# Performance work log

Hardware: AMD Instinct MI355X
Metric: run time of the kernel (lower is better)

The kernel has to match this reference:

```python
"""Two-layer hybrid streaming-encoder trunk.

Layer 0 (even): HGRN2 gated linear recurrence (mixer A) and Griffin RG-LRU (mixer B) run as
parallel head groups behind ONE combined input projection; each branch is Mamba-style widened
with its own SiLU gate path; the gated branch outputs are concatenated into ONE output projection.
Layer 1 (odd): Mamba-2 SSD mixer (grouped heads, causal depthwise conv on x/B/C, chunked scan,
SiLU gate + gated RMSNorm). Pre-RMSNorm before every layer, plain residual adds, final RMSNorm.
All mixers are causal per frame (hence chunk-causal with CHUNK = 64).

Input  x: (BATCH, SEQ, D_MODEL) float32
Output  : (BATCH, SEQ, D_MODEL) float32
"""
import jax, jax.numpy as jnp
from jax import lax
import numpy as np

D_MODEL = 4096
BATCH = 2
SEQ = 8192
DEPTH = 2

CHUNK = 64
EPS = 1e-6
CONV_W = 4
HG_DK = 128
HG_DV = 128
HG_HEADS = D_MODEL // HG_DK
HG_WIDTH = HG_HEADS * HG_DK
LRU_WIDTH = D_MODEL
LRU_BLOCK = 128
LRU_BLOCKS = LRU_WIDTH // LRU_BLOCK
LRU_C = 8.0
EVEN_IN = 4 * HG_WIDTH + 2 * LRU_WIDTH
EVEN_MIX = HG_WIDTH + LRU_WIDTH
SSD_INNER = 2 * D_MODEL
SSD_HEADDIM = 64
SSD_HEADS = SSD_INNER // SSD_HEADDIM
SSD_GROUPS = 8
SSD_HPG = SSD_HEADS // SSD_GROUPS
SSD_STATE = 128
SSD_CONV_DIM = SSD_INNER + 2 * SSD_GROUPS * SSD_STATE
ODD_IN = SSD_INNER + SSD_CONV_DIM + SSD_HEADS
N_EVEN = (DEPTH + 1) // 2
N_ODD = DEPTH // 2


def rmsnorm(x, w):
    xf = x.astype(jnp.float32)
    y = xf * lax.rsqrt(jnp.mean(xf * xf, axis=-1, keepdims=True) + EPS)
    return y * w.astype(jnp.float32)


def causal_conv(x, w, b):
    k_w = w.shape[0]
    s = x.shape[1]
    xp = jnp.pad(x, ((0, 0), (k_w - 1, 0), (0, 0)))
    out = b.astype(jnp.float32) + xp[:, 0:s] * w[0]
    for k in range(1, k_w):
        out = out + xp[:, k:k + s] * w[k]
    return out


def hgrn2(q_pre, f_pre, i_val, lb):
    bsz, s, _ = q_pre.shape
    n = s // CHUNK
    q = jax.nn.silu(q_pre.astype(jnp.float32))
    z = f_pre.astype(jnp.float32)
    lb = lb.astype(jnp.float32)
    logf = jnp.logaddexp(jnp.log(lb), jnp.log1p(-lb) + jax.nn.log_sigmoid(z))
    k = (1.0 - lb) * jax.nn.sigmoid(-z)

    def heads(t, d):
        return t.reshape(bsz, n, CHUNK, HG_HEADS, d).transpose(0, 3, 1, 2, 4)

    q, k, logf = heads(q, HG_DK), heads(k, HG_DK), heads(logf, HG_DK)
    v = heads(i_val.astype(jnp.float32), HG_DV)
    b = jnp.cumsum(logf, axis=3)
    ref = b[:, :, :, CHUNK // 2 - 1:CHUNK // 2]
    q_in = q * jnp.exp(b - ref)
    k_in = k * jnp.exp(ref - b)
    scores = jnp.einsum('bhnld,bhnsd->bhnls', q_in, k_in)
    causal = jnp.tril(jnp.ones((CHUNK, CHUNK), dtype=bool))
    scores = jnp.where(causal, scores, 0.0)
    o_intra = jnp.einsum('bhnls,bhnsv->bhnlv', scores, v)
    q_out = q * jnp.exp(b)
    k_st = k * jnp.exp(b[:, :, :, -1:] - b)
    g_last = jnp.exp(b[:, :, :, -1])

    def step(state, inp):
        qo, ks, vv, gl = inp
        o = jnp.einsum('bhld,bhdv->bhlv', qo, state)
        state = state * gl[..., None] + jnp.einsum('bhld,bhlv->bhdv', ks, vv)
        return state, o

    s0 = jnp.zeros((bsz, HG_HEADS, HG_DK, HG_DV), jnp.float32)
    xs = (jnp.moveaxis(q_out, 2, 0), jnp.moveaxis(k_st, 2, 0),
          jnp.moveaxis(v, 2, 0), jnp.moveaxis(g_last, 2, 0))
    _, o_inter = lax.scan(step, s0, xs)
    o = o_intra + jnp.moveaxis(o_inter, 0, 2)
    return o.transpose(0, 2, 3, 1, 4).reshape(bsz, s, HG_HEADS * HG_DV)


def _lin_combine(c1, c2):
    a1, b1 = c1
    a2, b2 = c2
    return a1 * a2, a2 * b1 + b2


def rglru(x, wa, ba, wx, bx, lam):
    bsz, s, _ = x.shape
    xf = x.astype(jnp.float32)
    xb = xf.reshape(bsz, s, LRU_BLOCKS, LRU_BLOCK)
    r = jax.nn.sigmoid(jnp.einsum('bsnj,njk->bsnk', xb, wa).reshape(bsz, s, LRU_WIDTH) + ba)
    ig = jax.nn.sigmoid(jnp.einsum('bsnj,njk->bsnk', xb, wx).reshape(bsz, s, LRU_WIDTH) + bx)
    log_a = -LRU_C * r * jax.nn.softplus(-lam.astype(jnp.float32))
    a = jnp.exp(log_a)
    u = jnp.sqrt(-jnp.expm1(2.0 * log_a)) * (ig * xf)
    _, h = lax.associative_scan(_lin_combine, (a, u), axis=1)
    return h


def ssd(x, dt, a_log, bm, cm, d_skip):
    bsz, s = x.shape[:2]
    n = s // CHUNK
    a = -jnp.exp(a_log.astype(jnp.float32))
    adt = (dt * a).reshape(bsz, n, CHUNK, SSD_GROUPS, SSD_HPG)
    cs = jnp.cumsum(adt, axis=2)
    xg = x.reshape(bsz, n, CHUNK, SSD_GROUPS, SSD_HPG, SSD_HEADDIM)
    xdt = xg * dt.reshape(bsz, n, CHUNK, SSD_GROUPS, SSD_HPG)[..., None]
    bc = bm.reshape(bsz, n, CHUNK, SSD_GROUPS, SSD_STATE)
    cc = cm.reshape(bsz, n, CHUNK, SSD_GROUPS, SSD_STATE)
    seg = cs[:, :, :, None] - cs[:, :, None, :]
    causal = jnp.tril(jnp.ones((CHUNK, CHUNK), dtype=bool))[:, :, None, None]
    decay = jnp.exp(jnp.where(causal, seg, -jnp.inf))
    cb = jnp.einsum('bnlgk,bnmgk->bnlmg', cc, bc)
    y_diag = jnp.einsum('bnlmgh,bnmghp->bnlghp', cb[..., None] * decay, xdt)
    dec_out = jnp.exp(cs)
    dec_st = jnp.exp(cs[:, :, -1:] - cs)
    g_last = jnp.exp(cs[:, :, -1])

    def step(state, inp):
        c_c, b_c, x_c, d_o, d_s, g_l = inp
        y = jnp.einsum('blgk,bghpk,blgh->blghp', c_c, state, d_o)
        state = state * g_l[..., None, None] + jnp.einsum('blgk,blgh,blghp->bghpk', b_c, d_s, x_c)
        return state, y

    s0 = jnp.zeros((bsz, SSD_GROUPS, SSD_HPG, SSD_HEADDIM, SSD_STATE), jnp.float32)
    xs = tuple(jnp.moveaxis(t, 1, 0) for t in (cc, bc, xdt, dec_out, dec_st, g_last))
    _, y_off = lax.scan(step, s0, xs)
    y = y_diag + jnp.moveaxis(y_off, 0, 1)
    y = y + xg * d_skip.reshape(SSD_GROUPS, SSD_HPG)[..., None]
    return y.reshape(bsz, s, SSD_INNER)


def even_layer(h, w_in, lb, a_norm_w, conv_w, conv_b, wa, ba, wx, bx, lam, w_out):
    proj = (h @ w_in).astype(jnp.float32)
    w = HG_WIDTH
    q = proj[..., 0:w]
    f = proj[..., w:2 * w]
    iv = proj[..., 2 * w:3 * w]
    g_a = proj[..., 3 * w:4 * w]
    x_b = proj[..., 4 * w:4 * w + LRU_WIDTH]
    g_b = proj[..., 4 * w + LRU_WIDTH:]
    o_a = rmsnorm(hgrn2(q, f, iv, lb), a_norm_w) * jax.nn.silu(g_a)
    o_b = rglru(causal_conv(x_b, conv_w, conv_b), wa, ba, wx, bx, lam) * jax.nn.silu(g_b)
    mix = jnp.concatenate([o_a, o_b], axis=-1).astype(h.dtype)
    return mix @ w_out


def odd_layer(h, w_in, conv_w, conv_b, dt_bias, a_log, d_skip, norm_w, w_out):
    bsz, s, _ = h.shape
    proj = (h @ w_in).astype(jnp.float32)
    z = proj[..., 0:SSD_INNER]
    xbc = proj[..., SSD_INNER:SSD_INNER + SSD_CONV_DIM]
    dt = proj[..., SSD_INNER + SSD_CONV_DIM:]
    xbc = jax.nn.silu(causal_conv(xbc, conv_w, conv_b))
    gk = SSD_GROUPS * SSD_STATE
    xs = xbc[..., 0:SSD_INNER].reshape(bsz, s, SSD_HEADS, SSD_HEADDIM)
    bm = xbc[..., SSD_INNER:SSD_INNER + gk].reshape(bsz, s, SSD_GROUPS, SSD_STATE)
    cm = xbc[..., SSD_INNER + gk:].reshape(bsz, s, SSD_GROUPS, SSD_STATE)
    dt = jax.nn.softplus(dt + dt_bias.astype(jnp.float32))
    y = ssd(xs, dt, a_log, bm, cm, d_skip.astype(jnp.float32))
    y = rmsnorm(y * jax.nn.silu(z), norm_w).astype(h.dtype)
    return y @ w_out


def setup_inputs(seed: int = 0) -> dict:
    key = jax.random.key(seed)
    ks = jax.random.split(key, 24)
    f32 = jnp.float32

    def nrm(k, shape, scale):
        return jax.random.normal(k, shape, f32) * scale

    x = jax.random.normal(ks[0], (BATCH, SEQ, D_MODEL), f32)
    norm_w = 1.0 + nrm(ks[1], (DEPTH, D_MODEL), 0.01)
    final_norm_w = 1.0 + nrm(ks[2], (D_MODEL,), 0.01)
    e_w_in = nrm(ks[3], (N_EVEN, D_MODEL, EVEN_IN), D_MODEL ** -0.5)
    lb_logits = nrm(ks[4], (DEPTH + 1, HG_WIDTH), 0.1)
    e_a_norm_w = 1.0 + nrm(ks[5], (N_EVEN, HG_WIDTH), 0.01)
    e_conv_w = nrm(ks[6], (N_EVEN, CONV_W, LRU_WIDTH), CONV_W ** -0.5)
    e_conv_b = nrm(ks[7], (N_EVEN, LRU_WIDTH), 0.01)
    e_wa = nrm(ks[8], (N_EVEN, LRU_BLOCKS, LRU_BLOCK, LRU_BLOCK), LRU_BLOCK ** -0.5)
    e_ba = nrm(ks[9], (N_EVEN, LRU_WIDTH), 0.01)
    e_wx = nrm(ks[10], (N_EVEN, LRU_BLOCKS, LRU_BLOCK, LRU_BLOCK), LRU_BLOCK ** -0.5)
    e_bx = nrm(ks[11], (N_EVEN, LRU_WIDTH), 0.01)
    a_pow = jax.random.uniform(ks[12], (N_EVEN, LRU_WIDTH), f32, 0.9, 0.999)
    a0 = a_pow ** (1.0 / LRU_C)
    e_lambda = jnp.log(a0) - jnp.log1p(-a0)
    e_w_out = nrm(ks[13], (N_EVEN, EVEN_MIX, D_MODEL), EVEN_MIX ** -0.5)
    o_w_in = nrm(ks[14], (N_ODD, D_MODEL, ODD_IN), D_MODEL ** -0.5)
    o_conv_w = nrm(ks[15], (N_ODD, CONV_W, SSD_CONV_DIM), CONV_W ** -0.5)
    o_conv_b = nrm(ks[16], (N_ODD, SSD_CONV_DIM), 0.01)
    dt0 = jnp.exp(jax.random.uniform(ks[17], (N_ODD, SSD_HEADS), f32, np.log(1e-3), np.log(1e-1)))
    o_dt_bias = dt0 + jnp.log(-jnp.expm1(-dt0))
    o_a_log = jnp.log(jax.random.uniform(ks[18], (N_ODD, SSD_HEADS), f32, 1.0, 16.0))
    o_d = 1.0 + nrm(ks[19], (N_ODD, SSD_HEADS), 0.1)
    o_norm_w = 1.0 + nrm(ks[20], (N_ODD, SSD_INNER), 0.01)
    o_w_out = nrm(ks[21], (N_ODD, SSD_INNER, D_MODEL), SSD_INNER ** -0.5)
    return {"x": x, "norm_w": norm_w, "e_w_in": e_w_in, "lb_logits": lb_logits,
            "e_a_norm_w": e_a_norm_w, "e_conv_w": e_conv_w, "e_conv_b": e_conv_b,
            "e_wa": e_wa, "e_ba": e_ba, "e_wx": e_wx, "e_bx": e_bx, "e_lambda": e_lambda,
            "e_w_out": e_w_out, "o_w_in": o_w_in, "o_conv_w": o_conv_w, "o_conv_b": o_conv_b,
            "o_dt_bias": o_dt_bias, "o_a_log": o_a_log, "o_d": o_d, "o_norm_w": o_norm_w,
            "o_w_out": o_w_out, "final_norm_w": final_norm_w}


def reference(x, norm_w, e_w_in, lb_logits, e_a_norm_w, e_conv_w, e_conv_b, e_wa, e_ba,
              e_wx, e_bx, e_lambda, e_w_out, o_w_in, o_conv_w, o_conv_b, o_dt_bias,
              o_a_log, o_d, o_norm_w, o_w_out, final_norm_w):
    lb_all = jnp.cumsum(jax.nn.softmax(lb_logits.astype(jnp.float32), axis=0), axis=0)
    h = x
    for l in range(DEPTH):
        hn = rmsnorm(h, norm_w[l]).astype(x.dtype)
        j = l // 2
        if l % 2 == 0:
            out = even_layer(hn, e_w_in[j], lb_all[l], e_a_norm_w[j], e_conv_w[j], e_conv_b[j],
                             e_wa[j], e_ba[j], e_wx[j], e_bx[j], e_lambda[j], e_w_out[j])
        else:
            out = odd_layer(hn, o_w_in[j], o_conv_w[j], o_conv_b[j], o_dt_bias[j], o_a_log[j],
                            o_d[j], o_norm_w[j], o_w_out[j])
        h = h + out.astype(x.dtype)
    return rmsnorm(h, final_norm_w).astype(x.dtype)
```

## Files before the change

kernel.hip:

```cpp
#include <hip/hip_runtime.h>
#include <cstdio>
#include <cstdint>

#ifndef MODE_MULTI
#define MODE_MULTI 0
#endif
#ifndef NAIVE_MIX0
#define NAIVE_MIX0 0
#endif
#ifndef NAIVE_MIX1
#define NAIVE_MIX1 0
#endif

#ifndef PROBE_REP
#define PROBE_REP 0
#endif

#ifndef PROBE_VAR
#define PROBE_VAR 0
#endif
#define GAS __attribute__((address_space(1)))
#define LAS __attribute__((address_space(3)))
#define DI __device__ __forceinline__
typedef unsigned short bf16;
// ... 540 lines not shown
    for (int jj = 0; jj < 4; ++jj) { u32x4 lo, hi;
        lo.x = pk2(v[0][jj], v[1][jj]); lo.y = pk2(v[2][jj], v[3][jj]); lo.z = pk2(v[4][jj], v[5][jj]); lo.w = pk2(v[6][jj], v[7][jj]);
        hi.x = pk2(v[8][jj], v[9][jj]); hi.y = pk2(v[10][jj], v[11][jj]); hi.z = pk2(v[12][jj], v[13][jj]); hi.w = pk2(v[14][jj], v[15][jj]);
        LAS uchar* p = scr + (4 * c16 + jj) * TSTR + q * 32; *(LAS u32x4*)p = lo; *(LAS u32x4*)(p + 16) = hi; }
    asm volatile("s_waitcnt lgkmcnt(0)" ::: "memory");
    const int c = lane & 7, nr = lane >> 3;
#pragma unroll
    for (int r = 0; r < 8; ++r) { const int n = nr + 8 * r;
        *(u32x4*)(WT + (size_t)(n0 + n) * K + k0 + 8 * c) = *(const LAS u32x4*)(scr + n * TSTR + c * 16); }
    asm volatile("s_waitcnt lgkmcnt(0)" ::: "memory");
}
DI void rms_row_to_bf16(const float* xrow, const float* w, bf16* orow, int lane) {
    const f32x4* xr = (const f32x4*)xrow + lane; const f32x4* wr = (const f32x4*)w + lane;
    f32x4 v[16]; float s = 0.f;
#pragma unroll
    for (int j = 0; j < 16; ++j) { v[j] = xr[64 * j]; s += (v[j].x * v[j].x + v[j].y * v[j].y) + (v[j].z * v[j].z + v[j].w * v[j].w); }
    const float rstd = __builtin_amdgcn_rsqf(wave_sum(s) * (1.f / 4096.f) + EPS);
    u32x2* o8 = (u32x2*)orow + lane;
#pragma unroll
    for (int j = 0; j < 16; ++j) { const f32x4 ww = wr[64 * j]; u32x2 p; p.x = pk2(v[j].x * rstd * ww.x, v[j].y * rstd * ww.y); p.y = pk2(v[j].z * rstd * ww.z, v[j].w * rstd * ww.w); o8[64 * j] = p; }
}
struct P0Args { const float* x; const float* norm_w; const float* e_w_in; const float* e_w_out; const float* o_w_in; const float* o_w_out; bf16 *W1, *W2, *W3, *W4, *HN; };
DI void p0_prologue(Frame& F, const P0Args& a) {
    LAS uchar* scr = F.lds + F.wave * 16384;
    const int gw = F.vcu * 8 + F.wave, NGW = F.G * 8;
    constexpr int I1 = (D / 64) * (N1 / 64);
    for (int it = gw; it < I1; it += NGW) p0_transpose_item(a.e_w_in, D, N1, a.W1, scr, it, F.lane);
    { u32x4* z = (u32x4*)(a.W3 + (size_t)N3 * D); const int nz = (N3P - N3) * D / 8; const u32x4 zero = {0u, 0u, 0u, 0u};
      for (int i = gw * 64 + F.lane; i < nz; i += NGW * 64) z[i] = zero; }
    for (int m = gw; m < M; m += NGW) rms_row_to_bf16(a.x + (size_t)m * D, a.norm_w, a.HN + (size_t)m * D, F.lane);
}
DI void p7_final(Frame& F, const bf16* in, float* out, const float* ssq, const float* fw) {
    const int gw = F.vcu * 8 + F.wave, NGW = F.G * 8;
    for (int m = gw; m < M; m += NGW) {
        const float rstd = __builtin_amdgcn_rsqf(ssq[m] * (1.f / 4096.f) + EPS);
        const u32x4* xr = (const u32x4*)(in + (size_t)m * D) + F.lane; f32x4* orow = (f32x4*)(out + (size_t)m * D) + 2 * F.lane; const f32x4* wr = (const f32x4*)fw + 2 * F.lane;
#pragma unroll
        for (int j = 0; j < 8; ++j) { const u32x4 w = xr[64 * j]; const f32x4 w0 = wr[128 * j], w1 = wr[128 * j + 1];
            orow[128 * j] = (f32x4){bflo(w.x), bfhi(w.x), bflo(w.y), bfhi(w.y)} * rstd * w0;
            orow[128 * j + 1] = (f32x4){bflo(w.z), bfhi(w.z), bflo(w.w), bfhi(w.w)} * rstd * w1; }
    }
}
template <int KSTEPS> DI f32x4 mma_tile(f32x4 acc, const LAS uchar* P, int sp, int p0, const LAS uchar* Q, int sq, int q0, int fr, int fq) {
    bf16x8 a[KSTEPS], b[KSTEPS];
#pragma unroll
    for (int ks = 0; ks < KSTEPS; ++ks) { a[ks] = *(const LAS bf16x8*)(P + (p0 + fr) * sp + ks * 64 + fq * 16); b[ks] = *(const LAS bf16x8*)(Q + (q0 + fr) * sq + ks * 64 + fq * 16); }
#pragma unroll
    for (int ks = 0; ks < KSTEPS; ++ks) acc = __builtin_amdgcn_mfma_f32_16x16x32_bf16(a[ks], b[ks], acc, 0, 0, 0);
    return acc;
}
constexpr int S128 = 288, S64 = 160;

struct Mix0Args { bf16* proj; const float* lb_logits; const float* a_norm_w; const float* conv_w; const float* conv_b; const float* wa; const float* ba; const float* wx; const float* bx; const float* lam; float* ssq_a; bf16* outp; int out_ld, oa_col, ob_col;
                  bf16* Pg; bf16* KSTg; float* GLg; int dummy; CvJob cv; };

DI void hgrn2_prep_all(Frame& F, const Mix0Args& a) {
    const int tid = F.tid, w = F.wave, lane = F.lane, fr = lane & 15, fq = lane >> 4;
    constexpr int PIMG = 2 * 64 * S128 + 128 * S64 + 4096;
    const int c2 = tid & 63, rg = tid >> 6;
    unsigned qr[8], fr_[8];
#define HP_LOAD(U_) do { const int h_ = (U_) & 31, n_ = ((U_) >> 5) & 127, b_ = (U_) >> 12; const size_t r_ = (size_t)b_ * SEQ + (size_t)n_ * 64 + 8 * rg; \
        _Pragma("unroll") for (int i = 0; i < 8; ++i) { qr[i] = *(const unsigned*)(a.proj + C_Q + h_ * 128 + 2 * c2 + (r_ + i) * N1); fr_[i] = *(const unsigned*)(a.proj + C_F + h_ * 128 + 2 * c2 + (r_ + i) * N1); } } while (0)
    if (F.vcu < 8192) HP_LOAD(F.vcu);
    float lb[2] = {0.f, 0.f}, oml[2] = {1.f, 1.f}; int h_prev = -1;
    int par = 0;
    for (int U = F.vcu; U < 8192; U += F.G, par ^= 1) {
    const int h = U & 31, n = (U >> 5) & 127, b = U >> 12;
    LAS uchar* QIN = F.lds + par * PIMG; LAS uchar* KIN = QIN + 64 * S128; LAS uchar* KST = KIN + 64 * S128; LAS float* TOT = (LAS float*)(KST + 128 * S64);
    if (h != h_prev) {
#pragma unroll
        for (int j = 0; j < 2; ++j) { const int col = h * 128 + 2 * c2 + j; const float l0 = a.lb_logits[col], l1 = a.lb_logits[4096 + col], l2 = a.lb_logits[8192 + col];
            const float mx = fmaxf(l0, fmaxf(l1, l2)); const float e0 = __expf(l0 - mx), e1 = __expf(l1 - mx), e2 = __expf(l2 - mx); lb[j] = e0 / (e0 + e1 + e2); oml[j] = 1.0f - lb[j]; }
        h_prev = h; }
    const size_t row0 = (size_t)b * SEQ + (size_t)n * 64;
    bf16* qcol = a.proj + C_Q + h * 128 + 2 * c2;
    unsigned qc[8], fc[8];
#pragma unroll
    for (int i = 0; i < 8; ++i) { qc[i] = qr[i]; fc[i] = fr_[i]; }
    if (U + F.G < 8192) HP_LOAD(U + F.G);
    float cum[2] = {0.f, 0.f}, cumv[8][2], kkv[8][2];
#pragma unroll
    for (int i = 0; i < 8; ++i)
#pragma unroll
        for (int j = 0; j < 2; ++j) { const float z = j ? bfhi(fc[i]) : bflo(fc[i]); const float e = fexp2(-LOG2E * z), sg = frcp(1.0f + e);
            const float fg = lb[j] + oml[j] * sg; cum[j] += flog2(fg); cumv[i][j] = cum[j]; kkv[i][j] = oml[j] * (1.0f - sg); }
    *(LAS f32x2*)(TOT + rg * 128 + 2 * c2) = (f32x2){cum[0], cum[1]};
    LDS_BAR();
    float off[2] = {0.f, 0.f}, ref[2] = {0.f, 0.f}, bl[2] = {0.f, 0.f};
#pragma unroll
    for (int g = 0; g < 8; ++g) { const f32x2 t = *(const LAS f32x2*)(TOT + g * 128 + 2 * c2);
        if (g < rg) { off[0] += t.x; off[1] += t.y; } if (g < 4) { ref[0] += t.x; ref[1] += t.y; } bl[0] += t.x; bl[1] += t.y; }
    float eref[2], ebl[2];
#pragma unroll
    for (int j = 0; j < 2; ++j) { eref[j] = fexp2(ref[j]); ebl[j] = fexp2(bl[j] - ref[j]); }
    const size_t T = ((size_t)(b * 32 + h)) * 128 + n;
    if (rg == 0) *(f32x2*)(a.GLg + T * 128 + 2 * c2) = (f32x2){fexp2(bl[0]), fexp2(bl[1])};
    float ksv[2][8];
#pragma unroll
    for (int i = 0; i < 8; ++i) { float qi[2], ki[2], qo[2];
#pragma unroll
        for (int j = 0; j < 2; ++j) { const float q = j ? bfhi(qc[i]) : bflo(qc[i]); const float qs = fsilu(q);
            const float e1 = fexp2(off[j] + cumv[i][j] - ref[j]), e2 = frcp(e1);
            qi[j] = qs * e1; ki[j] = kkv[i][j] * e2; qo[j] = qi[j] * eref[j]; ksv[j][i] = ki[j] * ebl[j]; }
        const int l = 8 * rg + i;
        *(LAS unsigned*)(QIN + l * S128 + c2 * 4) = pk2(qi[0], qi[1]);
        *(LAS unsigned*)(KIN + l * S128 + c2 * 4) = pk2(ki[0], ki[1]);
        if (!a.dummy) *(unsigned*)(qcol + (row0 + l) * N1) = pk2(qo[0], qo[1]); }
#pragma unroll
    for (int j = 0; j < 2; ++j) { u32x4 p; p.x = pk2(ksv[j][0], ksv[j][1]); p.y = pk2(ksv[j][2], ksv[j][3]); p.z = pk2(ksv[j][4], ksv[j][5]); p.w = pk2(ksv[j][6], ksv[j][7]);
        *(LAS u32x4*)(KST + (2 * c2 + j) * S64 + rg * 16) = p; }
    LDS_BAR();
#pragma unroll
    for (int i = 0; i < 2; ++i) { const int c = tid + 512 * i; *(u32x4*)(a.KSTg + T * 8192 + (size_t)c * 8) = *(const LAS u32x4*)(KST + (c >> 3) * S64 + (c & 7) * 16); }
    { const int l0_ = 16 * (w & 3);
#pragma unroll
      for (int t = 0; t < 2; ++t) { const int s0 = 16 * ((w >> 2) * 2 + t);
          f32x4 sc = (f32x4){0.f, 0.f, 0.f, 0.f};
          if (s0 <= l0_ + 15) sc = mma_tile<4>(sc, KIN, S128, s0, QIN, S128, l0_, fr, fq);
          const int l = l0_ + fr, s = s0 + 4 * fq;
          u32x2 p; p.x = pk2(s <= l ? sc[0] : 0.f, s + 1 <= l ? sc[1] : 0.f); p.y = pk2(s + 2 <= l ? sc[2] : 0.f, s + 3 <= l ? sc[3] : 0.f);
          *(u32x2*)(a.Pg + T * 4096 + (size_t)l * 64 + s) = p; } }
    }
#undef HP_LOAD
    LDS_BAR();
}

DI void hgrn2_scan_unit(Frame& F, const Mix0Args& a, int u) {
    const int tid = F.tid, w = F.wave, lane = F.lane, fr = lane & 15, fq = lane >> 4;
    const int b = u >> 7, h = (u >> 2) & 31, vs = u & 3;
    constexpr int O_PM = 0, O_KST = O_PM + 64 * S64, O_QOUT = O_KST + 128 * S64, O_VT = O_QOUT + 64 * S128, O_GL = O_VT + 32 * S64, IMG = O_GL + 512;
    LAS uchar* IMG0 = F.lds; LAS uchar* STB0 = IMG0 + 2 * IMG;
    const int ltile = w & 3, jtile = w >> 2, l0_ = 16 * ltile, v0_ = 16 * jtile;
    const f32x4 anw = *(const f32x4*)(a.a_norm_w + h * 128 + vs * 32 + v0_ + 4 * fq);
    const int vv = tid & 31, lg = tid >> 5;
    for (int i = tid; i < 32 * S128 / 16; i += 512) ((LAS u32x4*)STB0)[i] = (u32x4){0u, 0u, 0u, 0u};
    f32x4 st[2] = {(f32x4){0.f, 0.f, 0.f, 0.f}, (f32x4){0.f, 0.f, 0.f, 0.f}};
    const size_t rowbase = (size_t)b * SEQ;
    const bf16* qocol = a.proj + C_Q + h * 128;
    const bf16* vcol = a.proj + C_I + h * 128 + vs * 32 + vv;
    const bf16* gacol = a.proj + C_GA + h * 128 + vs * 32 + v0_ + 4 * fq;
    bf16* oacol = a.outp + a.oa_col + h * 128 + vs * 32 + v0_ + 4 * fq;
    const size_t Tb = ((size_t)(b * 32 + h)) * 128;
    u32x4 pr, kr[2], qr[2]; unsigned vr[4]; u32x2 gar; f32x4 glr;
#define HS_LOAD(n_) do { const long r0_ = (long)rowbase + (long)(n_) * 64; const size_t T_ = Tb + (n_); \
        pr = *(const u32x4*)(a.Pg + T_ * 4096 + (size_t)tid * 8); \
        _Pragma("unroll") for (int i = 0; i < 2; ++i) { const int c_ = tid + 512 * i; kr[i] = *(const u32x4*)(a.KSTg + T_ * 8192 + (size_t)c_ * 8); \
            qr[i] = *(const u32x4*)(qocol + (size_t)(r0_ + (c_ >> 4)) * N1 + (c_ & 15) * 8); } \
        _Pragma("unroll") for (int i = 0; i < 4; ++i) vr[i] = *(const unsigned short*)(vcol + (size_t)(r0_ + 4 * lg + i) * N1); \
        gar = *(const u32x2*)(gacol + (size_t)(r0_ + l0_ + fr) * N1); \
        glr = *(const f32x4*)(a.GLg + T_ * 128 + (tid & 31) * 4); } while (0)
#define HS_STAGE(img_) do { LAS uchar* I_ = (img_); \
        *(LAS u32x4*)(I_ + O_PM + (tid >> 3) * S64 + (tid & 7) * 16) = pr; \
        _Pragma("unroll") for (int i = 0; i < 2; ++i) { const int c = tid + 512 * i; \
            *(LAS u32x4*)(I_ + O_KST + (c >> 3) * S64 + (c & 7) * 16) = kr[i]; \
            *(LAS u32x4*)(I_ + O_QOUT + (c >> 4) * S128 + (c & 15) * 16) = qr[i]; } \
        { u32x2 p_; p_.x = vr[0] | (vr[1] << 16); p_.y = vr[2] | (vr[3] << 16); *(LAS u32x2*)(I_ + O_VT + vv * S64 + lg * 8) = p_; } \
        if (tid < 32) *(LAS f32x4*)(I_ + O_GL + tid * 16) = glr; } while (0)
    HS_LOAD(0);
    HS_STAGE(IMG0);
    u32x2 ga_cur = gar;
    HS_LOAD(1);
    LDS_BAR();
    u32x2 p_d = {0u, 0u}; float ss_d = 0.f;
    for (int n = 0; n < NCH; ++n) {
        const size_t row0 = rowbase + (size_t)n * 64;
        LAS uchar* Ic = IMG0 + (n & 1) * IMG; LAS uchar* In = IMG0 + ((n + 1) & 1) * IMG;
        LAS uchar* STBc = STB0 + (n & 1) * 32 * S128; LAS uchar* STBn = STB0 + ((n + 1) & 1) * 32 * S128;
        const u32x2 ga_next = gar;
        if (n + 1 < NCH) HS_STAGE(In);
        asm volatile("" : "+v"(pr), "+v"(kr[0]), "+v"(kr[1]), "+v"(qr[0]), "+v"(qr[1]), "+v"(vr[0]), "+v"(vr[1]), "+v"(vr[2]), "+v"(vr[3]), "+v"(gar), "+v"(glr) :: "memory");
        if (n > 0) { if (fq == 0) unsafeAtomicAdd(a.ssq_a + row0 - 64 + l0_ + fr, ss_d); *(u32x2*)(oacol + (row0 - 64 + l0_ + fr) * a.out_ld) = p_d; }
        if (n + 2 < NCH) HS_LOAD(n + 2);
        { bf16x8 qf[4], sf[4], pf[2], kf[2], v2[2][2]; f32x4 g4;
#pragma unroll
          for (int ks = 0; ks < 4; ++ks) { qf[ks] = *(const LAS bf16x8*)(Ic + O_QOUT + (l0_ + fr) * S128 + ks * 64 + fq * 16); sf[ks] = *(const LAS bf16x8*)(STBc + (v0_ + fr) * S128 + ks * 64 + fq * 16); }
#pragma unroll
          for (int ks = 0; ks < 2; ++ks) { pf[ks] = *(const LAS bf16x8*)(Ic + O_PM + (l0_ + fr) * S64 + ks * 64 + fq * 16); kf[ks] = *(const LAS bf16x8*)(Ic + O_KST + (16 * w + fr) * S64 + ks * 64 + fq * 16);
#pragma unroll
              for (int vt = 0; vt < 2; ++vt) v2[vt][ks] = *(const LAS bf16x8*)(Ic + O_VT + (16 * vt + fr) * S64 + ks * 64 + fq * 16); }
          g4 = *(const LAS f32x4*)(Ic + O_GL + (16 * w + 4 * fq) * 4);
          f32x4 oacc = (f32x4){0.f, 0.f, 0.f, 0.f};
#pragma unroll
          for (int ks = 0; ks < 4; ++ks) oacc = __builtin_amdgcn_mfma_f32_16x16x32_bf16(sf[ks], qf[ks], oacc, 0, 0, 0);
#pragma unroll
          for (int ks = 0; ks < 2; ++ks) oacc = __builtin_amdgcn_mfma_f32_16x16x32_bf16(jtile ? v2[1][ks] : v2[0][ks], pf[ks], oacc, 0, 0, 0);
#pragma unroll
          for (int vt = 0; vt < 2; ++vt) { st[vt] = st[vt] * g4;
#pragma unroll
              for (int ks = 0; ks < 2; ++ks) st[vt] = __builtin_amdgcn_mfma_f32_16x16x32_bf16(kf[ks], v2[vt][ks], st[vt], 0, 0, 0);
              u32x2 p; p.x = pk2(st[vt][0], st[vt][1]); p.y = pk2(st[vt][2], st[vt][3]);
              *(LAS u32x2*)(STBn + (16 * vt + fr) * S128 + (16 * w + 4 * fq) * 2) = p; }
          float ss = (oacc[0] * oacc[0] + oacc[1] * oacc[1]) + (oacc[2] * oacc[2] + oacc[3] * oacc[3]);
          ss_d = fq_sum(ss);
          const float g0 = bflo(ga_cur.x), g1 = bfhi(ga_cur.x), g2 = bflo(ga_cur.y), g3 = bfhi(ga_cur.y);
          p_d.x = pk2(oacc[0] * anw[0] * fsilu(g0), oacc[1] * anw[1] * fsilu(g1)); p_d.y = pk2(oacc[2] * anw[2] * fsilu(g2), oacc[3] * anw[3] * fsilu(g3)); }
        ga_cur = ga_next;
        LDS_BAR();
    }
    { const size_t rl = rowbase + (size_t)(NCH - 1) * 64 + l0_ + fr; if (fq == 0) unsafeAtomicAdd(a.ssq_a + rl, ss_d); *(u32x2*)(oacol + rl * a.out_ld) = p_d; }
#undef HS_LOAD
#undef HS_STAGE
}

DI void rglru_scan_unit(Frame& F, const Mix0Args& a, int u) {
    const int tid = F.tid, w = F.wave, lane = F.lane, fr = lane & 15, fq = lane >> 4;
    const int b = u >> 7, nb = (u >> 2) & 31, qq = u & 3, cb = nb * 128;
    LAS uchar* XC0 = F.lds; LAS uchar* WAT = XC0 + 2 * 64 * S128; LAS uchar* WXT = WAT + 32 * S128;
    LAS float* SEG0 = (LAS float*)(WXT + 32 * S128); LAS float* HPREV = SEG0 + 2 * 1024;
    LAS uchar* CVS = F.lds + 65536 + w * 9216;
    const int gw = F.vcu * 8 + w, NGW = F.G * 8; const bool cv_on = (u == F.vcu);
    f32x4 cvv[16];
#pragma unroll
    for (int i = 0; i < 16; ++i) cvv[i] = (f32x4){0.f, 0.f, 0.f, 0.f};
    { const int j = tid & 31, kg = tid >> 5; float wv[8], xv[8];
#pragma unroll
      for (int i = 0; i < 8; ++i) { const size_t o = ((size_t)(nb * 128 + 8 * kg + i)) * 128 + qq * 32 + j; wv[i] = a.wa[o]; xv[i] = a.wx[o]; }
      u32x4 p; p.x = pk2(wv[0], wv[1]); p.y = pk2(wv[2], wv[3]); p.z = pk2(wv[4], wv[5]); p.w = pk2(wv[6], wv[7]); *(LAS u32x4*)(WAT + j * S128 + kg * 16) = p;
      p.x = pk2(xv[0], xv[1]); p.y = pk2(xv[2], xv[3]); p.z = pk2(xv[4], xv[5]); p.w = pk2(xv[6], xv[7]); *(LAS u32x4*)(WXT + j * S128 + kg * 16) = p; }
    if (tid < 64) HPREV[tid] = 0.f;
    const int c2 = tid & 63, rg = tid >> 6;
    float cw[4][2], cbs[2];
#pragma unroll
    for (int j = 0; j < 2; ++j) { const int ch = cb + 2 * c2 + j; cbs[j] = a.conv_b[ch];
#pragma unroll
        for (int k = 0; k < 4; ++k) cw[k][j] = a.conv_w[k * 4096 + ch]; }
    const int ltile = w & 3, jtile = w >> 2, l0_ = 16 * ltile, jj = 16 * jtile + fr, co = cb + qq * 32 + jj;
    const float bav = a.ba[co], bxv = a.bx[co], sp8l2 = 8.0f * LOG2E * log1pf(__expf(-a.lam[co]));
    const size_t rowbase = (size_t)b * SEQ;
    const bf16* xcol = a.proj + C_XB + cb + 2 * c2;
    const bf16* gbcol = a.proj + C_GB + co; bf16* obcol = a.outp + a.ob_col + co;
    unsigned xr[11], gbr[4];
#define RG_LOAD(n_) do { const long r0_ = (long)rowbase + (long)(n_) * 64; \
        _Pragma("unroll") for (int i = 0; i < 11; ++i) xr[i] = ((n_) == 0 && 8 * rg - 3 + i < 0) ? 0u : *(const unsigned*)(xcol + (size_t)(r0_ + 8 * rg - 3 + i) * N1); \
        _Pragma("unroll") for (int i = 0; i < 4; ++i) gbr[i] = *(const unsigned short*)(gbcol + (size_t)(r0_ + l0_ + 4 * fq + i) * N1); } while (0)
#define RG_STAGE(xc_) do { LAS uchar* X_ = (xc_); \
        _Pragma("unroll") for (int i = 0; i < 8; ++i) { f32x2 s2 = (f32x2){cbs[0], cbs[1]}; \
            _Pragma("unroll") for (int k = 0; k < 4; ++k) s2 += (f32x2){cw[k][0], cw[k][1]} * (f32x2){bflo(xr[i + k]), bfhi(xr[i + k])}; \
            *(LAS unsigned*)(X_ + (8 * rg + i) * S128 + c2 * 4) = pk2(s2.x, s2.y); } } while (0)
    RG_LOAD(0);
    RG_STAGE(XC0);
    unsigned gb_cur[4];
#pragma unroll
    for (int i = 0; i < 4; ++i) gb_cur[i] = gbr[i];
    RG_LOAD(1);
    LDS_BAR();
    for (int n = 0; n < NCH; ++n) {
        const size_t row0 = rowbase + (size_t)n * 64;
        LAS uchar* XCc = XC0 + (n & 1) * 64 * S128; LAS uchar* XCn = XC0 + ((n + 1) & 1) * 64 * S128;
        LAS float* SEGA = SEG0 + (n & 1) * 1024; LAS float* SEGH = SEGA + 512;
        unsigned gb_next[4];
#pragma unroll
        for (int i = 0; i < 4; ++i) gb_next[i] = gbr[i];
        if (n + 1 < NCH) RG_STAGE(XCn);
        if (n + 2 < NCH) RG_LOAD(n + 2);
        if (cv_on && (n & 3) == 0) { const int idx = (n >> 2) * NGW + gw; if (idx < CV_NIT) cv_issue(a.cv, idx, lane, cvv); }
// ... 312 lines not shown
            xs[tid] = s / (1.0f + expf(-s)); }
        const float xx = bf2f(a.proj[rowi * N3P + C_DT + h]) + dtb; const float dt = xx > 20.f ? xx : log1pf(expf(xx)); const float da = expf(dt * A);
        __syncthreads();
#pragma unroll
        for (int i = 0; i < 32; ++i) { S[i] = S[i] * da + dt * xs[pg * 32 + i] * Bv; float y = Cv * S[i];
#pragma unroll
            for (int off = 1; off < 64; off <<= 1) y += __shfl_xor(y, off);
            if (lane == 0) red[wv][i] = y; }
        __syncthreads();
        if (tid < 64) { const int p = tid; const float y = red[(p >> 5) * 2][p & 31] + red[(p >> 5) * 2 + 1][p & 31] + Dh * xs[p];
            bf16* zp = a.proj + rowi * N3P + C_Z + h * 64 + p; const float z = bf2f(*zp); const float yy = y * (z / (1.0f + expf(-z)));
            float ss = yy * yy;
#pragma unroll
            for (int off = 1; off < 64; off <<= 1) ss += __shfl_xor(ss, off);
            if (p == 0) unsafeAtomicAdd(a.ssq_y + rowi, ss);
            *zp = (bf16)(pk2(yy, 0.f) & 0xffffu); }
        __syncthreads();
    }
}
#endif
struct Args { const float* in[22]; float* out; unsigned char* ws; int ph_lo, ph_hi, dummy, pad; };
constexpr int NPHASE = 10;
__global__ void __launch_bounds__(512, 2) fwd(Args args) {
    extern __shared__ __attribute__((aligned(16))) unsigned char lds[];
    Frame F;
    F.lds = (LAS uchar*)lds;
    F.MISC = (volatile LAS unsigned*)(F.lds + MISC_OFF);
    F.tid = threadIdx.x; F.lane = F.tid & 63; F.wave = __builtin_amdgcn_readfirstlane(F.tid >> 6);
    F.G = gridDim.x; { const int bx = blockIdx.x; F.vcu = (F.G % 8 == 0) ? (bx % 8) * (F.G / 8) + bx / 8 : bx; }
    unsigned char* ws = args.ws;
    F.ctl = (unsigned*)(ws + WS_CTL);
    for (int u = F.tid; u < (LDS_BYTES - LDSCTL_OFF) / 4; u += 512) ((LAS unsigned*)(F.lds + LDSCTL_OFF))[u] = 0u;
    __syncthreads();
    const int lo = args.ph_lo, hi = args.ph_hi;
    XcdBarrier bar; bar.bar = F.ctl + CW_BAR; bar.x = 0; bar.st = nullptr;
    if (hi - lo > 1) bar = xcd_barrier_post(F.ctl + CW_BAR, F.MISC + 8);
#define IN(k) (lo <= (k) && (k) < hi)
#define BOTH(k) (IN(k) && IN((k) + 1))
    const float* x = args.in[0]; const float* norm_w = args.in[1];
    bf16* W1 = (bf16*)(ws + WS_W1); bf16* W2 = (bf16*)(ws + WS_W2); bf16* W3 = (bf16*)(ws + WS_W3); bf16* W4 = (bf16*)(ws + WS_W4);
    bf16* HN = (bf16*)(ws + WS_HN); bf16* PROJ = (bf16*)(ws + WS_PROJ);
    float* ssq_a = (float*)(F.ctl + CW_SSQA); float* ssq_h1 = (float*)(F.ctl + CW_SSQH1); float* ssq_y = (float*)(F.ctl + CW_SSQY); float* ssq_h2 = (float*)(F.ctl + CW_SSQH2);
    constexpr int NOJ = 1 << 30;
    const bool dmy = args.dummy != 0; float* ssq_dmy = (float*)(F.ctl + CW_DUMMY);

    if (IN(0)) { const P0Args pa{x, norm_w, args.in[2], args.in[12], args.in[13], args.in[20], W1, W2, W3, W4, HN};
        p0_prologue(F, pa); if (BOTH(0)) xcd_barrier(bar); }
    if (IN(1)) { pg8::Gemm g{HN, W1, M, N1, D, D, D, NOJ, 0, 0}; pg8::StaticOrder S; S.init(M, N1, F.G, (int)blockIdx.x);
        pg8::EpiBf16 E{PROJ, N1, nullptr};
        pg8::gemm_phase<pg8::EpiBf16, pg8::StaticOrder, true, true>(F.lds, g, S, E);
        if (BOTH(1)) xcd_barrier(bar); }
    if (IN(2) || IN(3)) { const Mix0Args ma{PROJ, args.in[3], args.in[4], args.in[5], args.in[6], args.in[7], args.in[8], args.in[9], args.in[10], args.in[11], dmy ? ssq_dmy : ssq_a,
            PROJ, N1, dmy ? C_F : C_I, dmy ? C_F : C_GB, (bf16*)(ws + WS_PG), (bf16*)(ws + WS_HN), (float*)(ws + WS_GL), dmy ? 1 : 0,
            CvJob{args.in[12], args.in[13], args.in[20], norm_w + D, args.in[19], W2, W3, W4}};
        if (IN(2)) { hgrn2_prep_all(F, ma); if (BOTH(2)) xcd_barrier(bar); }
        if (IN(3)) { for (int u = F.vcu; u < 256; u += F.G) hgrn2_scan_unit(F, ma, u);
                     for (int u = F.vcu; u < 256; u += F.G) rglru_scan_unit(F, ma, u); if (BOTH(3)) xcd_barrier(bar); } }
    if (IN(4)) { pg8::Gemm g{PROJ + C_I, W2, M, D, K2, N1, K2, 64, (long)(C_GB - C_I - 4096) * 2, 0}; pg8::StaticOrder S; S.init(M, D, F.G, (int)blockIdx.x, 4);
        pg8::EpiRes16 E{x, nullptr, HN, ssq_a, nullptr, dmy ? ssq_dmy : ssq_h1};
        pg8::gemm_phase<pg8::EpiRes16, pg8::StaticOrder, true, true>(F.lds, g, S, E);
        if (BOTH(4)) xcd_barrier(bar); }
    if (IN(5)) { { pg8::Gemm g{HN, W3, M, N3DT, D, D, D, NOJ, 0, 0}; pg8::StaticOrder S; S.init(M, N3DT, F.G, (int)blockIdx.x);
          pg8::EpiBf16 E{PROJ, N3P, ssq_h1};
          pg8::gemm_phase<pg8::EpiBf16, pg8::StaticOrder, true, true>(F.lds, g, S, E); }
        { pg8::Gemm g{HN, W3 + (size_t)N3DT * D, M, 256, 1024, D, D, NOJ, 0, 2048}; pg8::KSplitOrder S; S.init(M, F.G, (int)blockIdx.x);
          pg8::EpiDtPart E{(float*)(ws + WS_W1), ssq_h1};
          pg8::gemm_phase<pg8::EpiDtPart, pg8::KSplitOrder, true, true>(F.lds, g, S, E); }
        if (BOTH(5)) xcd_barrier(bar); }
    if (IN(6) || IN(7)) { const Mix1Args ma{PROJ, args.in[14], args.in[15], args.in[16], args.in[17], args.in[18], args.in[19], dmy ? ssq_dmy : ssq_y, dmy ? (bf16*)(ws + WS_DUMMY1) : PROJ, dmy ? 8192 : N3P, dmy ? 0 : C_Z,
            (bf16*)(ws + WS_PREP), (bf16*)(ws + WS_PREP + 32 * MiB), (bf16*)(ws + WS_PREP + 64 * MiB), (float*)(ws + WS_PREP + 80 * MiB), dmy ? (args.dummy >> 4) : 0, (const float*)(ws + WS_W1)};
        if (IN(6)) { for (int U = F.vcu; U < 2048; U += F.G) ssd_prep_unit(F, ma, U); if (BOTH(6)) xcd_barrier(bar); }
        if (IN(7)) { for (int u = F.vcu; u < 256; u += F.G) ssd_unit(F, ma, u); if (BOTH(7)) xcd_barrier(bar); } }
    const bool fuse_fin = (F.G == 256);
    if (IN(8)) { pg8::Gemm g{PROJ + C_Z, W4, M, D, K4, N3P, K4, NOJ, 0, 0};
        if (fuse_fin) { pg8::StaticOrder S; S.init(M, D, F.G, (int)blockIdx.x, 2);
            pg8::EpiFinal E{HN, dmy ? (float*)(ws + WS_DUMMY1) : args.out, args.in[21], ssq_y, dmy ? ssq_dmy : ssq_h2, F.ctl + CW_PANEL + (dmy ? 64 * 64 : 0), F.ctl + CW_CODE};
            pg8::gemm_phase<pg8::EpiFinal, pg8::StaticOrder, true, true>(F.lds, g, S, E); }
        else { pg8::StaticOrder S; S.init(M, D, F.G, (int)blockIdx.x, 4);
            pg8::EpiRes16 E{nullptr, HN, dmy ? (bf16*)(ws + WS_DUMMY1) : HN, nullptr, ssq_y, dmy ? ssq_dmy : ssq_h2};
            pg8::gemm_phase<pg8::EpiRes16, pg8::StaticOrder, true, true>(F.lds, g, S, E);
            if (BOTH(8)) xcd_barrier(bar); } }
    if (IN(9) && !fuse_fin) p7_final(F, HN, dmy ? (float*)(ws + WS_DUMMY1) : args.out, ssq_h2, args.in[21]);
#undef IN
#undef BOTH
}

extern "C" void kernel_launch(void* const* d_in, const int* in_sizes, int n_in, void* d_out, int out_size, void* d_ws, size_t ws_size, hipStream_t stream) {
    static int grid = 0;
    if (grid == 0) {
        if (n_in != 22 || out_size != M * D || ws_size < WS_END) { fprintf(stderr, "kernel_launch: unexpected problem (n_in %d out %d ws %zu)\n", n_in, out_size, ws_size); grid = -1; return; }
        int dev = 0, cus = 0, per_cu = 0;
        if (hipGetDevice(&dev) != hipSuccess || hipDeviceGetAttribute(&cus, hipDeviceAttributeMultiprocessorCount, dev) != hipSuccess) { grid = -1; return; }
        if (hipFuncSetAttribute((const void*)fwd, hipFuncAttributeMaxDynamicSharedMemorySize, LDS_BYTES) != hipSuccess) { fprintf(stderr, "kernel_launch: hipFuncSetAttribute failed\n"); grid = -1; return; }
        if (hipOccupancyMaxActiveBlocksPerMultiprocessor(&per_cu, (const void*)fwd, 512, LDS_BYTES) != hipSuccess || per_cu < 1) fprintf(stderr, "kernel_launch: occupancy query reports %d\n", per_cu);
        (void)hipGetLastError();
        grid = cus;
    }
    if (grid < 0) return;
    (void)hipMemsetAsync((char*)d_ws + WS_CTL, 0, CTL_ZERO_BYTES, stream);
    Args a{};
    for (int i = 0; i < 22; ++i) a.in[i] = (const float*)d_in[i];
    a.out = (float*)d_out; a.ws = (unsigned char*)d_ws;
#if MODE_MULTI
    for (int ph = 0; ph < NPHASE; ++ph) {
        a.ph_lo = ph; a.ph_hi = ph + 1;
#if NAIVE_MIX0
        if (ph == 2) continue;
// ... 17 lines not shown
```

Measured before the change: 7.953 ms.

## Pre-swizzle HGRN2 operands into MFMA fragment layout and load directly to registers

```diff
diff --git a/kernel.hip b/kernel.hip
--- a/kernel.hip
+++ b/kernel.hip
@@ -616,7 +616,7 @@
 constexpr int S128 = 288, S64 = 160;
 
 struct Mix0Args { bf16* proj; const float* lb_logits; const float* a_norm_w; const float* conv_w; const float* conv_b; const float* wa; const float* ba; const float* wx; const float* bx; const float* lam; float* ssq_a; bf16* outp; int out_ld, oa_col, ob_col;
-                  bf16* Pg; bf16* KSTg; float* GLg; int dummy; CvJob cv; };
+                  bf16* Pg; bf16* KSTg; float* GLg; int dummy; CvJob cv; bf16* Qg; float* EREFg; };
 
 DI void hgrn2_prep_all(Frame& F, const Mix0Args& a) {
     const int tid = F.tid, w = F.wave, lane = F.lane, fr = lane & 15, fq = lane >> 4;
@@ -658,24 +658,26 @@
 #pragma unroll
     for (int j = 0; j < 2; ++j) { eref[j] = fexp2(ref[j]); ebl[j] = fexp2(bl[j] - ref[j]); }
     const size_t T = ((size_t)(b * 32 + h)) * 128 + n;
-    if (rg == 0) *(f32x2*)(a.GLg + T * 128 + 2 * c2) = (f32x2){fexp2(bl[0]), fexp2(bl[1])};
+    if (rg == 0) { *(f32x2*)(a.GLg + T * 128 + 2 * c2) = (f32x2){fexp2(bl[0]), fexp2(bl[1])}; *(f32x2*)(a.EREFg + T * 128 + 2 * c2) = (f32x2){eref[0], eref[1]}; }
     float ksv[2][8];
 #pragma unroll
-    for (int i = 0; i < 8; ++i) { float qi[2], ki[2], qo[2];
+    for (int i = 0; i < 8; ++i) { float qi[2], ki[2];
 #pragma unroll
         for (int j = 0; j < 2; ++j) { const float q = j ? bfhi(qc[i]) : bflo(qc[i]); const float qs = fsilu(q);
             const float e1 = fexp2(off[j] + cumv[i][j] - ref[j]), e2 = frcp(e1);
-            qi[j] = qs * e1; ki[j] = kkv[i][j] * e2; qo[j] = qi[j] * eref[j]; ksv[j][i] = ki[j] * ebl[j]; }
+            qi[j] = qs * e1; ki[j] = kkv[i][j] * e2; ksv[j][i] = ki[j] * ebl[j]; }
         const int l = 8 * rg + i;
         *(LAS unsigned*)(QIN + l * S128 + c2 * 4) = pk2(qi[0], qi[1]);
         *(LAS unsigned*)(KIN + l * S128 + c2 * 4) = pk2(ki[0], ki[1]);
-        if (!a.dummy) *(unsigned*)(qcol + (row0 + l) * N1) = pk2(qo[0], qo[1]); }
+        }
 #pragma unroll
     for (int j = 0; j < 2; ++j) { u32x4 p; p.x = pk2(ksv[j][0], ksv[j][1]); p.y = pk2(ksv[j][2], ksv[j][3]); p.z = pk2(ksv[j][4], ksv[j][5]); p.w = pk2(ksv[j][6], ksv[j][7]);
         *(LAS u32x4*)(KST + (2 * c2 + j) * S64 + rg * 16) = p; }
     LDS_BAR();
 #pragma unroll
-    for (int i = 0; i < 2; ++i) { const int c = tid + 512 * i; *(u32x4*)(a.KSTg + T * 8192 + (size_t)c * 8) = *(const LAS u32x4*)(KST + (c >> 3) * S64 + (c & 7) * 16); }
+    for (int i = 0; i < 2; ++i) { const int c = tid + 512 * i, ln = c & 63;
+        *(u32x4*)(a.Qg + T * 8192 + (size_t)c * 8) = *(const LAS u32x4*)(QIN + (16 * (c >> 8) + (ln & 15)) * S128 + ((c >> 6) & 3) * 64 + (ln >> 4) * 16);
+        *(u32x4*)(a.KSTg + T * 8192 + (size_t)c * 8) = *(const LAS u32x4*)(KST + (16 * (c >> 7) + (ln & 15)) * S64 + ((c >> 6) & 1) * 64 + (ln >> 4) * 16); }
     { const int l0_ = 16 * (w & 3);
 #pragma unroll
       for (int t = 0; t < 2; ++t) { const int s0 = 16 * ((w >> 2) * 2 + t);
@@ -683,88 +685,96 @@
           if (s0 <= l0_ + 15) sc = mma_tile<4>(sc, KIN, S128, s0, QIN, S128, l0_, fr, fq);
           const int l = l0_ + fr, s = s0 + 4 * fq;
           u32x2 p; p.x = pk2(s <= l ? sc[0] : 0.f, s + 1 <= l ? sc[1] : 0.f); p.y = pk2(s + 2 <= l ? sc[2] : 0.f, s + 3 <= l ? sc[3] : 0.f);
-          *(u32x2*)(a.Pg + T * 4096 + (size_t)l * 64 + s) = p; } }
+          *(u32x2*)((char*)(a.Pg + T * 4096) + ((((w & 3) * 2 + (w >> 2)) * 64 + (2 * t + (fq >> 1)) * 16 + fr) * 16 + 8 * (fq & 1))) = p; } }
     }
 #undef HP_LOAD
     LDS_BAR();
 }
 
+struct HgEa { unsigned v[4]; f32x4 er; };
+struct HgOp { bf16x8 qf[4], pf[2], kf[2]; f32x4 g4; u32x2 ga; };
 DI void hgrn2_scan_unit(Frame& F, const Mix0Args& a, int u) {
     const int tid = F.tid, w = F.wave, lane = F.lane, fr = lane & 15, fq = lane >> 4;
     const int b = u >> 7, h = (u >> 2) & 31, vs = u & 3;
-    constexpr int O_PM = 0, O_KST = O_PM + 64 * S64, O_QOUT = O_KST + 128 * S64, O_VT = O_QOUT + 64 * S128, O_GL = O_VT + 32 * S64, IMG = O_GL + 512;
-    LAS uchar* IMG0 = F.lds; LAS uchar* STB0 = IMG0 + 2 * IMG;
+    constexpr int VIMG = 32 * S64;
+    LAS uchar* VT0 = F.lds; LAS uchar* STB0 = VT0 + 2 * VIMG;
     const int ltile = w & 3, jtile = w >> 2, l0_ = 16 * ltile, v0_ = 16 * jtile;
     const f32x4 anw = *(const f32x4*)(a.a_norm_w + h * 128 + vs * 32 + v0_ + 4 * fq);
     const int vv = tid & 31, lg = tid >> 5;
     for (int i = tid; i < 32 * S128 / 16; i += 512) ((LAS u32x4*)STB0)[i] = (u32x4){0u, 0u, 0u, 0u};
     f32x4 st[2] = {(f32x4){0.f, 0.f, 0.f, 0.f}, (f32x4){0.f, 0.f, 0.f, 0.f}};
-    const size_t rowbase = (size_t)b * SEQ;
-    const bf16* qocol = a.proj + C_Q + h * 128;
-    const bf16* vcol = a.proj + C_I + h * 128 + vs * 32 + vv;
-    const bf16* gacol = a.proj + C_GA + h * 128 + vs * 32 + v0_ + 4 * fq;
-    bf16* oacol = a.outp + a.oa_col + h * 128 + vs * 32 + v0_ + 4 * fq;
-    const size_t Tb = ((size_t)(b * 32 + h)) * 128;
-    u32x4 pr, kr[2], qr[2]; unsigned vr[4]; u32x2 gar; f32x4 glr;
-#define HS_LOAD(n_) do { const long r0_ = (long)rowbase + (long)(n_) * 64; const size_t T_ = Tb + (n_); \
-        pr = *(const u32x4*)(a.Pg + T_ * 4096 + (size_t)tid * 8); \
-        _Pragma("unroll") for (int i = 0; i < 2; ++i) { const int c_ = tid + 512 * i; kr[i] = *(const u32x4*)(a.KSTg + T_ * 8192 + (size_t)c_ * 8); \
-            qr[i] = *(const u32x4*)(qocol + (size_t)(r0_ + (c_ >> 4)) * N1 + (c_ & 15) * 8); } \
-        _Pragma("unroll") for (int i = 0; i < 4; ++i) vr[i] = *(const unsigned short*)(vcol + (size_t)(r0_ + 4 * lg + i) * N1); \
-        gar = *(const u32x2*)(gacol + (size_t)(r0_ + l0_ + fr) * N1); \
-        glr = *(const f32x4*)(a.GLg + T_ * 128 + (tid & 31) * 4); } while (0)
-#define HS_STAGE(img_) do { LAS uchar* I_ = (img_); \
-        *(LAS u32x4*)(I_ + O_PM + (tid >> 3) * S64 + (tid & 7) * 16) = pr; \
-        _Pragma("unroll") for (int i = 0; i < 2; ++i) { const int c = tid + 512 * i; \
-            *(LAS u32x4*)(I_ + O_KST + (c >> 3) * S64 + (c & 7) * 16) = kr[i]; \
-            *(LAS u32x4*)(I_ + O_QOUT + (c >> 4) * S128 + (c & 15) * 16) = qr[i]; } \
-        { u32x2 p_; p_.x = vr[0] | (vr[1] << 16); p_.y = vr[2] | (vr[3] << 16); *(LAS u32x2*)(I_ + O_VT + vv * S64 + lg * 8) = p_; } \
-        if (tid < 32) *(LAS f32x4*)(I_ + O_GL + tid * 16) = glr; } while (0)
-    HS_LOAD(0);
-    HS_STAGE(IMG0);
-    u32x2 ga_cur = gar;
-    HS_LOAD(1);
+    const size_t rowbase = (size_t)b * SEQ; const size_t Tb = ((size_t)(b * 32 + h)) * 128;
+    const unsigned voq = (unsigned)((ltile * 256 + lane) * 16), vop = (unsigned)((ltile * 128 + lane) * 16), vok = (unsigned)((w * 128 + lane) * 16), vog = (unsigned)((16 * w + 4 * fq) * 4);
+    unsigned vov[4];
+#pragma unroll
+    for (int i = 0; i < 4; ++i) vov[i] = (unsigned)((4 * lg + i) * N1 + C_I + h * 128 + vs * 32 + vv) * 2u;
+    const unsigned voga = (unsigned)((l0_ + fr) * N1 + C_GA + h * 128 + vs * 32 + v0_ + 4 * fq) * 2u;
+    const unsigned voo = (unsigned)((l0_ + fr) * a.out_ld + a.oa_col + h * 128 + vs * 32 + v0_ + 4 * fq) * 2u, vos = (unsigned)(l0_ + fr) * 4u;
+    const char* const pQ = (const char*)a.Qg; const char* const pPm = (const char*)a.Pg; const char* const pK = (const char*)a.KSTg; const char* const pG = (const char*)a.GLg;
+    const char* const pE = (const char*)a.EREFg; const char* const pP = (const char*)a.proj; char* const pO = (char*)a.outp; char* const pS = (char*)a.ssq_a;
+    auto load_ea = [&](int n_, HgEa& r) __attribute__((always_inline)) {
+        const char* uV = pP + (rowbase + (size_t)n_ * 64) * (size_t)(N1 * 2); const char* uE = pE + (Tb + n_) * 512;
+#pragma unroll
+        for (int i = 0; i < 4; ++i) r.v[i] = *(const unsigned short*)(uV + vov[i]);
+        r.er = *(const f32x4*)(uE + vog); };
+    auto load_op = [&](int n_, HgOp& r) __attribute__((always_inline)) {
+        const size_t T_ = Tb + n_; const char* uQ = pQ + T_ * 16384; const char* uPm = pPm + T_ * 8192; const char* uK = pK + T_ * 16384; const char* uG = pG + T_ * 512;
+        const char* uGa = pP + (rowbase + (size_t)n_ * 64) * (size_t)(N1 * 2);
+#pragma unroll
+        for (int ks = 0; ks < 4; ++ks) r.qf[ks] = *(const bf16x8*)(uQ + ks * 1024 + voq);
+#pragma unroll
+        for (int ks = 0; ks < 2; ++ks) { r.pf[ks] = *(const bf16x8*)(uPm + ks * 1024 + vop); r.kf[ks] = *(const bf16x8*)(uK + ks * 1024 + vok); }
+        r.g4 = *(const f32x4*)(uG + vog); r.ga = *(const u32x2*)(uGa + voga); };
+    u32x2 p_d = {0u, 0u}; float ss_d = 0.f;
+    auto put = [&](int n_) __attribute__((always_inline)) {
+        const size_t r0_ = rowbase + (size_t)n_ * 64;
+        if (fq == 0) unsafeAtomicAdd((float*)(pS + r0_ * 4 + vos), ss_d);
+        *(u32x2*)(pO + r0_ * (size_t)(a.out_ld * 2) + voo) = p_d; };
+    auto stage = [&](const HgEa& e, LAS uchar* VT) __attribute__((always_inline)) {
+        u32x2 p_; p_.x = e.v[0] | (e.v[1] << 16); p_.y = e.v[2] | (e.v[3] << 16); *(LAS u32x2*)(VT + vv * S64 + lg * 8) = p_; };
+    auto compute = [&](int n, const HgOp& o, const f32x4 er_next, LAS uchar* VTc) __attribute__((always_inline)) {
+        LAS uchar* STBc = STB0 + (n & 1) * 32 * S128; LAS uchar* STBn = STB0 + ((n + 1) & 1) * 32 * S128;
+        bf16x8 sf[4], v2[2][2];
+#pragma unroll
+        for (int ks = 0; ks < 4; ++ks) sf[ks] = *(const LAS bf16x8*)(STBc + (v0_ + fr) * S128 + ks * 64 + fq * 16);
+#pragma unroll
+        for (int ks = 0; ks < 2; ++ks) {
+#pragma unroll
+            for (int vt = 0; vt < 2; ++vt) v2[vt][ks] = *(const LAS bf16x8*)(VTc + (16 * vt + fr) * S64 + ks * 64 + fq * 16); }
+        f32x4 oacc = (f32x4){0.f, 0.f, 0.f, 0.f};
+#pragma unroll
+        for (int ks = 0; ks < 4; ++ks) oacc = __builtin_amdgcn_mfma_f32_16x16x32_bf16(sf[ks], o.qf[ks], oacc, 0, 0, 0);
+#pragma unroll
+        for (int ks = 0; ks < 2; ++ks) oacc = __builtin_amdgcn_mfma_f32_16x16x32_bf16(jtile ? v2[1][ks] : v2[0][ks], o.pf[ks], oacc, 0, 0, 0);
+#pragma unroll
+        for (int vt = 0; vt < 2; ++vt) { st[vt] = st[vt] * o.g4;
+#pragma unroll
+            for (int ks = 0; ks < 2; ++ks) st[vt] = __builtin_amdgcn_mfma_f32_16x16x32_bf16(o.kf[ks], v2[vt][ks], st[vt], 0, 0, 0);
+            const f32x4 se = st[vt] * er_next;
+            u32x2 p; p.x = pk2(se[0], se[1]); p.y = pk2(se[2], se[3]);
+            *(LAS u32x2*)(STBn + (16 * vt + fr) * S128 + (16 * w + 4 * fq) * 2) = p; }
+        const float ss = (oacc[0] * oacc[0] + oacc[1] * oacc[1]) + (oacc[2] * oacc[2] + oacc[3] * oacc[3]);
+        ss_d = fq_sum(ss);
+        const float g0 = bflo(o.ga.x), g1 = bfhi(o.ga.x), g2 = bflo(o.ga.y), g3 = bfhi(o.ga.y);
+        p_d.x = pk2(oacc[0] * anw[0] * fsilu(g0), oacc[1] * anw[1] * fsilu(g1)); p_d.y = pk2(oacc[2] * anw[2] * fsilu(g2), oacc[3] * anw[3] * fsilu(g3)); };
+    auto step = [&](int n, HgEa& ea, HgEa& eb, HgOp& oa, HgOp& ob) __attribute__((always_inline)) {
+        asm volatile("" : "+v"(ea.v[0]), "+v"(ea.v[1]), "+v"(ea.v[2]), "+v"(ea.v[3]), "+v"(ea.er), "+v"(oa.g4), "+v"(oa.ga) :: "memory");
+        asm volatile("" : "+v"(oa.qf[0]), "+v"(oa.qf[1]), "+v"(oa.qf[2]), "+v"(oa.qf[3]), "+v"(oa.pf[0]), "+v"(oa.pf[1]), "+v"(oa.kf[0]), "+v"(oa.kf[1]) :: "memory");
+        if (n > 0) put(n - 1);
+        if (n + 2 < NCH) load_ea(n + 2, eb);
+        if (n + 1 < NCH) load_op(n + 1, ob);
+        if (n + 1 < NCH) stage(ea, VT0 + ((n + 1) & 1) * VIMG);
+        compute(n, oa, ea.er, VT0 + (n & 1) * VIMG);
+        LDS_BAR(); };
+    HgEa e0, e1; HgOp o0, o1;
+    load_ea(0, e0); load_op(0, o0);
+    stage(e0, VT0);
+    load_ea(1, e1);
     LDS_BAR();
-    u32x2 p_d = {0u, 0u}; float ss_d = 0.f;
-    for (int n = 0; n < NCH; ++n) {
-        const size_t row0 = rowbase + (size_t)n * 64;
-        LAS uchar* Ic = IMG0 + (n & 1) * IMG; LAS uchar* In = IMG0 + ((n + 1) & 1) * IMG;
-        LAS uchar* STBc = STB0 + (n & 1) * 32 * S128; LAS uchar* STBn = STB0 + ((n + 1) & 1) * 32 * S128;
-        const u32x2 ga_next = gar;
-        if (n + 1 < NCH) HS_STAGE(In);
-        asm volatile("" : "+v"(pr), "+v"(kr[0]), "+v"(kr[1]), "+v"(qr[0]), "+v"(qr[1]), "+v"(vr[0]), "+v"(vr[1]), "+v"(vr[2]), "+v"(vr[3]), "+v"(gar), "+v"(glr) :: "memory");
-        if (n > 0) { if (fq == 0) unsafeAtomicAdd(a.ssq_a + row0 - 64 + l0_ + fr, ss_d); *(u32x2*)(oacol + (row0 - 64 + l0_ + fr) * a.out_ld) = p_d; }
-        if (n + 2 < NCH) HS_LOAD(n + 2);
-        { bf16x8 qf[4], sf[4], pf[2], kf[2], v2[2][2]; f32x4 g4;
-#pragma unroll
-          for (int ks = 0; ks < 4; ++ks) { qf[ks] = *(const LAS bf16x8*)(Ic + O_QOUT + (l0_ + fr) * S128 + ks * 64 + fq * 16); sf[ks] = *(const LAS bf16x8*)(STBc + (v0_ + fr) * S128 + ks * 64 + fq * 16); }
-#pragma unroll
-          for (int ks = 0; ks < 2; ++ks) { pf[ks] = *(const LAS bf16x8*)(Ic + O_PM + (l0_ + fr) * S64 + ks * 64 + fq * 16); kf[ks] = *(const LAS bf16x8*)(Ic + O_KST + (16 * w + fr) * S64 + ks * 64 + fq * 16);
-#pragma unroll
-              for (int vt = 0; vt < 2; ++vt) v2[vt][ks] = *(const LAS bf16x8*)(Ic + O_VT + (16 * vt + fr) * S64 + ks * 64 + fq * 16); }
-          g4 = *(const LAS f32x4*)(Ic + O_GL + (16 * w + 4 * fq) * 4);
-          f32x4 oacc = (f32x4){0.f, 0.f, 0.f, 0.f};
-#pragma unroll
-          for (int ks = 0; ks < 4; ++ks) oacc = __builtin_amdgcn_mfma_f32_16x16x32_bf16(sf[ks], qf[ks], oacc, 0, 0, 0);
-#pragma unroll
-          for (int ks = 0; ks < 2; ++ks) oacc = __builtin_amdgcn_mfma_f32_16x16x32_bf16(jtile ? v2[1][ks] : v2[0][ks], pf[ks], oacc, 0, 0, 0);
-#pragma unroll
-          for (int vt = 0; vt < 2; ++vt) { st[vt] = st[vt] * g4;
-#pragma unroll
-              for (int ks = 0; ks < 2; ++ks) st[vt] = __builtin_amdgcn_mfma_f32_16x16x32_bf16(kf[ks], v2[vt][ks], st[vt], 0, 0, 0);
-              u32x2 p; p.x = pk2(st[vt][0], st[vt][1]); p.y = pk2(st[vt][2], st[vt][3]);
-              *(LAS u32x2*)(STBn + (16 * vt + fr) * S128 + (16 * w + 4 * fq) * 2) = p; }
-          float ss = (oacc[0] * oacc[0] + oacc[1] * oacc[1]) + (oacc[2] * oacc[2] + oacc[3] * oacc[3]);
-          ss_d = fq_sum(ss);
-          const float g0 = bflo(ga_cur.x), g1 = bfhi(ga_cur.x), g2 = bflo(ga_cur.y), g3 = bfhi(ga_cur.y);
-          p_d.x = pk2(oacc[0] * anw[0] * fsilu(g0), oacc[1] * anw[1] * fsilu(g1)); p_d.y = pk2(oacc[2] * anw[2] * fsilu(g2), oacc[3] * anw[3] * fsilu(g3)); }
-        ga_cur = ga_next;
-        LDS_BAR();
-    }
-    { const size_t rl = rowbase + (size_t)(NCH - 1) * 64 + l0_ + fr; if (fq == 0) unsafeAtomicAdd(a.ssq_a + rl, ss_d); *(u32x2*)(oacol + rl * a.out_ld) = p_d; }
-#undef HS_LOAD
-#undef HS_STAGE
-}
+    for (int n = 0; n < NCH; n += 2) { step(n, e1, e0, o0, o1); step(n + 1, e0, e1, o1, o0); }
+    put(NCH - 1);
+}
+
 
 DI void rglru_scan_unit(Frame& F, const Mix0Args& a, int u) {
     const int tid = F.tid, w = F.wave, lane = F.lane, fr = lane & 15, fq = lane >> 4;
@@ -1183,7 +1193,7 @@
         if (BOTH(1)) xcd_barrier(bar); }
     if (IN(2) || IN(3)) { const Mix0Args ma{PROJ, args.in[3], args.in[4], args.in[5], args.in[6], args.in[7], args.in[8], args.in[9], args.in[10], args.in[11], dmy ? ssq_dmy : ssq_a,
             PROJ, N1, dmy ? C_F : C_I, dmy ? C_F : C_GB, (bf16*)(ws + WS_PG), (bf16*)(ws + WS_HN), (float*)(ws + WS_GL), dmy ? 1 : 0,
-            CvJob{args.in[12], args.in[13], args.in[20], norm_w + D, args.in[19], W2, W3, W4}};
+            CvJob{args.in[12], args.in[13], args.in[20], norm_w + D, args.in[19], W2, W3, W4}, (bf16*)(ws + WS_W1), (float*)(ws + WS_W1 + 128 * MiB)};
         if (IN(2)) { hgrn2_prep_all(F, ma); if (BOTH(2)) xcd_barrier(bar); }
         if (IN(3)) { for (int u = F.vcu; u < 256; u += F.G) hgrn2_scan_unit(F, ma, u);
                      for (int u = F.vcu; u < 256; u += F.G) rglru_scan_unit(F, ma, u); if (BOTH(3)) xcd_barrier(bar); } }
```

After: 7.940 ms (median of 2 runs). Within noise of the previous version (-0.2%).
